# Kernel tuning notes

Measured on AMD Instinct MI355X. Metric: run time of the kernel, lower is better.

The kernel has to match this reference:

```python
import math
import jax
import jax.numpy as jnp
from jax import lax

D_MODEL = 2048
BATCH = 2
SEQ = 4096
DEPTH = 4

GRID_W = 64
CTX_LEN = 256
N_MIXERS = 3
N_LAYERS_A = (DEPTH + 2) // N_MIXERS
N_LAYERS_B = (DEPTH + 1) // N_MIXERS
N_LAYERS_C = DEPTH // N_MIXERS
N_MOD = 9
D_FF = 5632
RMS_EPS = 1e-6
NEG_INF = -1e30
CHUNK = 128
A_WIDTH = D_MODEL
A_GROUPS = 16
A_GROUP_DIM = A_WIDTH // A_GROUPS
N_HEADS = 16
HEAD_DIM = D_MODEL // N_HEADS
WIN_H = 8
WIN_W = 16
C_WIDTH = D_MODEL
C_GROUP = 16
C_GROUPS = C_WIDTH // C_GROUP
C_STATE = 64
DT_MIN = 1e-3
DT_MAX = 1e-1


def _rms_norm(x, gain):
    xf = x.astype(jnp.float32)
    xf = xf * lax.rsqrt(jnp.mean(xf * xf, axis=-1, keepdims=True) + RMS_EPS)
    return (xf * gain.astype(jnp.float32)).astype(x.dtype)


def _adaln(cond, w, b):
    m = jax.nn.silu(cond) @ w + b
    return m.reshape(cond.shape[0], N_MOD, D_MODEL)


def _sublayer_in(h, gain, mod, s):
    shift = mod[:, 3 * s, None, :]
    scale = mod[:, 3 * s + 1, None, :]
    return _rms_norm(h, gain) * (1.0 + scale) + shift


def _sublayer_gate(mod, s):
    return mod[:, 3 * s + 2, None, :]


def _swiglu(x, w_gu, w_down):
    g, u = jnp.split(x @ w_gu, 2, axis=-1)
    return (jax.nn.silu(g) * u) @ w_down


def _chunk_gmlp(x, w_in, v_gain, w_s, b_s, w_out):
    bsz, length, _ = x.shape
    u, v = jnp.split(jax.nn.gelu(x @ w_in), 2, axis=-1)
    v = _rms_norm(v, v_gain).reshape(bsz, length // CHUNK, CHUNK, A_GROUPS, A_GROUP_DIM)
    s = jnp.einsum("gpq,bnqgc->bnpgc", w_s, v) + b_s.T[None, None, :, :, None]
    return (u * s.reshape(bsz, length, A_WIDTH)) @ w_out


def _nat_project(h, w_qkv, q_gain, k_gain):
    bsz, length, _ = h.shape
    qkv = (h @ w_qkv).reshape(bsz, length, 3, N_HEADS, HEAD_DIM)
    return _rms_norm(qkv[:, :, 0], q_gain), _rms_norm(qkv[:, :, 1], k_gain), qkv[:, :, 2]


def _neighbourhood_attention(h, hc, w_qkv, q_gain, k_gain, rpb, w_out, ctx_out):
    bsz, length, _ = h.shape
    rows = length // GRID_W
    kh = min(WIN_H, rows)
    scale = HEAD_DIM ** -0.5
    q, k, v = _nat_project(h, w_qkv, q_gain, k_gain)
    qc, kc, vc = _nat_project(hc, w_qkv, q_gain, k_gain)
    grid = (bsz, rows, GRID_W, N_HEADS, HEAD_DIM)
    q, k, v = q.reshape(grid), k.reshape(grid), v.reshape(grid)
    qcol = jnp.arange(GRID_W)[:, None]
    kcol = jnp.arange(GRID_W)[None, :]
    cstart = jnp.clip(qcol - WIN_W // 2, 0, GRID_W - WIN_W)
    col_valid = (kcol >= cstart) & (kcol < cstart + WIN_W)
    dc_idx = jnp.clip(kcol - qcol, 1 - WIN_W, WIN_W - 1) + (WIN_W - 1)
    n_win = kh * GRID_W

    def row_block(r):
        rstart = jnp.clip(r - kh // 2, 0, rows - kh)
        q_r = lax.dynamic_index_in_dim(q, r, axis=1, keepdims=False)
        k_r = lax.dynamic_slice_in_dim(k, rstart, kh, axis=1)
        v_r = lax.dynamic_slice_in_dim(v, rstart, kh, axis=1)
        dr_idx = rstart + jnp.arange(kh) - r + (WIN_H - 1)
        bias = rpb[:, dr_idx[None, :, None], dc_idx[:, None, :]]
        s_win = jnp.einsum("bqhd,bjkhd->bhqjk", q_r, k_r, preferred_element_type=jnp.float32) * scale
        s_win = jnp.where(col_valid[:, None, :], s_win + bias, NEG_INF)
        s_ctx = jnp.einsum("bqhd,bchd->bhqc", q_r, kc, preferred_element_type=jnp.float32) * scale
        p = jax.nn.softmax(jnp.concatenate([s_win.reshape(bsz, N_HEADS, GRID_W, n_win), s_ctx], axis=-1), axis=-1)
        p_win = p[..., :n_win].reshape(bsz, N_HEADS, GRID_W, kh, GRID_W).astype(v.dtype)
        p_ctx = p[..., n_win:].astype(vc.dtype)
        return jnp.einsum("bhqjk,bjkhd->bqhd", p_win, v_r) + jnp.einsum("bhqc,bchd->bqhd", p_ctx, vc)

    o = lax.map(row_block, jnp.arange(rows))
    y = jnp.moveaxis(o, 0, 1).reshape(bsz, length, D_MODEL) @ w_out
    y_ctx = None
    if ctx_out:
        s = jnp.einsum("bqhd,bkhd->bhqk", qc, kc, preferred_element_type=jnp.float32) * scale
        p = jax.nn.softmax(s, axis=-1).astype(vc.dtype)
        y_ctx = jnp.einsum("bhqk,bkhd->bqhd", p, vc).reshape(bsz, hc.shape[1], D_MODEL) @ w_out
    return y, y_ctx


def _ssm_combine(e1, e2):
    a1, b1 = e1
    a2, b2 = e2
    return a1 * a2, a2 * b1 + b2


def _s5_direction(u, uc, a_re, a_im, log_dt, b_re, b_im, c_re, c_im, reverse, ctx_out):
    f32 = jnp.float32
    lam = lax.complex(a_re.astype(f32), a_im.astype(f32))
    dt = jnp.exp(log_dt.astype(f32))[:, None]
    a_bar = jnp.exp(lam * dt)
    b_bar = ((a_bar - 1.0) / lam)[..., None] * lax.complex(b_re.astype(f32), b_im.astype(f32))
    b_bar_re, b_bar_im = jnp.real(b_bar), jnp.imag(b_bar)
    c_re32, c_im32 = c_re.astype(f32), c_im.astype(f32)

    def drive(w):
        wg = w.astype(f32).reshape(w.shape[0], w.shape[1], C_GROUPS, C_GROUP)
        return lax.complex(jnp.einsum("gpc,blgc->blgp", b_bar_re, wg),
                           jnp.einsum("gpc,blgc->blgp", b_bar_im, wg))

    def scan(bu):
        a = jnp.broadcast_to(a_bar, (1,) + bu.shape[1:])
        return lax.associative_scan(_ssm_combine, (a, bu), reverse=reverse, axis=1)[1]

    def readout(hs):
        y = (jnp.einsum("gcp,blgp->blgc", c_re32, jnp.real(hs))
             - jnp.einsum("gcp,blgp->blgc", c_im32, jnp.imag(hs)))
        return y.reshape(hs.shape[0], hs.shape[1], C_WIDTH)

    hs_ctx = scan(drive(uc))
    h0 = hs_ctx[:, 0] if reverse else hs_ctx[:, -1]
    start = -1 if reverse else 0
    bu = drive(u).at[:, start].add(a_bar * h0)
    y = readout(scan(bu))
    y_ctx = readout(hs_ctx) if ctx_out else None
    return y, y_ctx


def _glu(y, w_glu):
    a, g = jnp.split(jax.nn.gelu(y) @ w_glu, 2, axis=-1)
    return a * jax.nn.sigmoid(g)


def _s5_mixer(h, hc, w_in, a_re, a_im, log_dt, b_re, b_im, c_re, c_im, d_skip, w_glu, ctx_out):
    u = h @ w_in
    uc = hc @ w_in
    y = d_skip * u.astype(jnp.float32)
    y_ctx = d_skip * uc.astype(jnp.float32) if ctx_out else None
    for di, rev in enumerate((False, True)):
        yd, yd_ctx = _s5_direction(u, uc, a_re[di], a_im[di], log_dt[di], b_re[di], b_im[di],
                                   c_re[di], c_im[di], rev, ctx_out)
        y = y + yd
        if ctx_out:
            y_ctx = y_ctx + yd_ctx
    out_ctx = _glu(y_ctx, w_glu) if ctx_out else None
    return _glu(y, w_glu), out_ctx


def setup_inputs(seed: int = 0) -> dict:
    key = jax.random.key(seed)
    ks = iter(jax.random.split(key, 40))
    f32 = jnp.float32

    def nrm(shape, s):
        return jax.random.normal(next(ks), shape, f32) * s

    D = D_MODEL
    n_idx = jnp.arange(C_STATE, dtype=f32)
    return {
        "x": nrm((BATCH, SEQ, D), 1.0),
        "c": nrm((BATCH, D), 1.0),
        "ctx": nrm((BATCH, CTX_LEN, D), 1.0),
        "c_ctx": nrm((D,), 1.0),
        "w_ada": nrm((DEPTH, D, N_MOD * D), 0.5 * D ** -0.5),
        "b_ada": nrm((DEPTH, N_MOD * D), 0.02),
        "norm_g": 1.0 + nrm((DEPTH, 3, D), 0.02),
        "ffn_w_gu": nrm((DEPTH, 2, D, 2 * D_FF), D ** -0.5),
        "ffn_w_down": nrm((DEPTH, 2, D_FF, D), D_FF ** -0.5),
        "a_w_in": nrm((N_LAYERS_A, D, 2 * A_WIDTH), D ** -0.5),
        "a_v_gain": 1.0 + nrm((N_LAYERS_A, A_WIDTH), 0.02),
        "a_w_s": nrm((N_LAYERS_A, A_GROUPS, CHUNK, CHUNK), CHUNK ** -0.5),
        "a_b_s": nrm((N_LAYERS_A, A_GROUPS, CHUNK), 0.02),
        "a_w_out": nrm((N_LAYERS_A, A_WIDTH, D), A_WIDTH ** -0.5),
        "b_w_qkv": nrm((N_LAYERS_B, D, 3 * D), D ** -0.5),
        "b_q_gain": 1.0 + nrm((N_LAYERS_B, HEAD_DIM), 0.02),
        "b_k_gain": 1.0 + nrm((N_LAYERS_B, HEAD_DIM), 0.02),
        "b_rpb": nrm((N_LAYERS_B, N_HEADS, 2 * WIN_H - 1, 2 * WIN_W - 1), 0.02),
        "b_w_out": nrm((N_LAYERS_B, D, D), D ** -0.5),
        "c_w_in": nrm((N_LAYERS_C, D, C_WIDTH), D ** -0.5),
        "c_a_re": -0.5 + nrm((N_LAYERS_C, 2, C_GROUPS, C_STATE), 0.01),
        "c_a_im": math.pi * n_idx + nrm((N_LAYERS_C, 2, C_GROUPS, C_STATE), 0.01),
        "c_log_dt": jax.random.uniform(next(ks), (N_LAYERS_C, 2, C_GROUPS), f32,
                                       minval=math.log(DT_MIN), maxval=math.log(DT_MAX)),
        "c_b_re": nrm((N_LAYERS_C, 2, C_GROUPS, C_STATE, C_GROUP), (2 * C_GROUP) ** -0.5),
        "c_b_im": nrm((N_LAYERS_C, 2, C_GROUPS, C_STATE, C_GROUP), (2 * C_GROUP) ** -0.5),
        "c_c_re": nrm((N_LAYERS_C, 2, C_GROUPS, C_GROUP, C_STATE), (2 * C_STATE) ** -0.5),
        "c_c_im": nrm((N_LAYERS_C, 2, C_GROUPS, C_GROUP, C_STATE), (2 * C_STATE) ** -0.5),
        "c_d": nrm((N_LAYERS_C, C_WIDTH), 1.0),
        "c_w_glu": nrm((N_LAYERS_C, C_WIDTH, 2 * D), C_WIDTH ** -0.5),
    }


def reference(x, c, ctx, c_ctx, w_ada, b_ada, norm_g, ffn_w_gu, ffn_w_down,
              a_w_in, a_v_gain, a_w_s, a_b_s, a_w_out,
              b_w_qkv, b_q_gain, b_k_gain, b_rpb, b_w_out,
              c_w_in, c_a_re, c_a_im, c_log_dt, c_b_re, c_b_im, c_c_re, c_c_im, c_d, c_w_glu):
    h, hc = x, ctx
    for i in range(DEPTH):
        kind = i % N_MIXERS
        j = i // N_MIXERS
        last = i == DEPTH - 1
        ctx_in = (not last) or kind != 0
        ctx_out = not last
        mod = _adaln(c, w_ada[i], b_ada[i])
        mod_c = _adaln(c_ctx[None], w_ada[i], b_ada[i])

        h = h + 0.5 * _sublayer_gate(mod, 0) * _swiglu(_sublayer_in(h, norm_g[i, 0], mod, 0),
                                                       ffn_w_gu[i, 0], ffn_w_down[i, 0])
        if ctx_in:
            hc = hc + 0.5 * _sublayer_gate(mod_c, 0) * _swiglu(_sublayer_in(hc, norm_g[i, 0], mod_c, 0),
                                                               ffn_w_gu[i, 0], ffn_w_down[i, 0])
        xin = _sublayer_in(h, norm_g[i, 1], mod, 1)
        if kind == 0:
            y = _chunk_gmlp(xin, a_w_in[j], a_v_gain[j], a_w_s[j], a_b_s[j], a_w_out[j])
            y_c = None
            if ctx_out:
                xin_c = _sublayer_in(hc, norm_g[i, 1], mod_c, 1)
                y_c = _chunk_gmlp(xin_c, a_w_in[j], a_v_gain[j], a_w_s[j], a_b_s[j], a_w_out[j])
        elif kind == 1:
            xin_c = _sublayer_in(hc, norm_g[i, 1], mod_c, 1)
            y, y_c = _neighbourhood_attention(xin, xin_c, b_w_qkv[j], b_q_gain[j], b_k_gain[j],
                                              b_rpb[j], b_w_out[j], ctx_out)
        else:
            xin_c = _sublayer_in(hc, norm_g[i, 1], mod_c, 1)
            y, y_c = _s5_mixer(xin, xin_c, c_w_in[j], c_a_re[j], c_a_im[j], c_log_dt[j],
                               c_b_re[j], c_b_im[j], c_c_re[j], c_c_im[j], c_d[j], c_w_glu[j], ctx_out)
        h = h + _sublayer_gate(mod, 1) * y
        h = h + 0.5 * _sublayer_gate(mod, 2) * _swiglu(_sublayer_in(h, norm_g[i, 2], mod, 2),
                                                       ffn_w_gu[i, 1], ffn_w_down[i, 1])
        if ctx_out:
            hc = hc + _sublayer_gate(mod_c, 1) * y_c
            hc = hc + 0.5 * _sublayer_gate(mod_c, 2) * _swiglu(_sublayer_in(hc, norm_g[i, 2], mod_c, 2),
                                                               ffn_w_gu[i, 1], ffn_w_down[i, 1])
    return h
```

## Files before the change

kernel.hip:

```cpp
#include <hip/hip_runtime.h>
#include <cstdio>
#include <cstdint>
namespace pg8 {
#define PG8_LAS __attribute__((address_space(3)))
typedef unsigned short bf16_t;
typedef short bf16x8 __attribute__((ext_vector_type(8)));
typedef float f32x4 __attribute__((ext_vector_type(4)));
typedef unsigned u32x4 __attribute__((ext_vector_type(4)));
constexpr int BM = 256, BK = 64, HALF = 128, HTB = HALF * BK * 2  , STAGE_BYTES = 8 * HTB, NXCD = 8, WGM = 8;

__host__ __device__ __forceinline__ int lds_byte(int r, int c) { const int st = (r >> 4) * 2 + (c >> 5), rr = r & 15, cc = c & 31, ob = rr * 64 + cc * 2; return st * 1024 + (ob ^ (((ob >> 9) & 1) << 5)); }
__host__ __device__ __forceinline__ void stage_rc(int b, int& R, int& C) { const int st = b / 1024, sb = b % 1024, swz = sb ^ (((sb >> 9) & 1) << 5); R = (st >> 1) * 16 + swz / 64; C = (st & 1) * 32 + (swz % 64) / 2; }
__host__ __device__ __forceinline__ int perm32(int rho) { const int n = rho >> 4, i = rho & 15; return 8 * (i >> 2) + 4 * n + (i & 3); }

struct Unit { int pm, pn, kt0, nkt, part; };
struct Gemm { const bf16_t* A; const bf16_t* Bt; int M, N, K; };

struct StaticOrder {
    int nM, nN, nwg, G, c, nkt;
    __host__ __device__ void init(int M, int N, int K, int G_, int c_) { nM = M / BM; nN = N / BM; nwg = nM * nN; G = G_; c = c_; nkt = K / BK; }
    __host__ __device__ bool next(int i, Unit& u) const {
        const long L = (long)i * G + c; if (L >= nwg) return false;
        int wgid = (int)L; { const int q = nwg / NXCD, r = nwg % NXCD, xcd = wgid % NXCD, off = wgid / NXCD; wgid = (xcd < r ? xcd * (q + 1) : r * (q + 1) + (xcd - r) * q) + off; }
        const int nig = WGM * nN, gid = wgid / nig, fm = gid * WGM, gsz = (nM - fm) < WGM ? (nM - fm) : WGM;
// ... 369 lines not shown
constexpr size_t WS_BQKV = 857 * MiB, WS_BWO = 881 * MiB, WS_CWIN = 889 * MiB, WS_CGLU = 897 * MiB, WS_END = 977 * MiB;
constexpr int CW_BAR = 4096, BAR_STRIDE = 3584;
static_assert((CW_BAR + 48 * BAR_STRIDE) * 4 <= (int)MiB, "ctl");
constexpr int LDS_BYTES = 147456;
constexpr int MISC_OFF = 131072 + 320;

__device__ __forceinline__ float bf2f(unsigned short b) { return __uint_as_float(((unsigned)b) << 16); }
__device__ __forceinline__ unsigned pk_bf16(float lo, float hi) { return pg8::cvt_pk_bf16(lo, hi); }
__device__ __forceinline__ unsigned pk_bf16_m(float lo, float hi) { unsigned r; asm volatile("v_cvt_pk_bf16_f32 %0, %1, %2\n\ts_nop 1" : "=v"(r) : "v"(lo), "v"(hi)); return r; }
__device__ __forceinline__ float wave_sum(float v) {
#pragma unroll
    for (int o = 1; o < 64; o <<= 1) v += __shfl_xor(v, o);
    return v;
}

#define OPAQUE_V(x) asm volatile("" : "+v"(x))
struct Args { const float* in[29]; float* out; unsigned char* ws; int ph_lo, ph_hi, li, pad; };

__device__ __forceinline__ void tr_item(const float* W, int K, int N, bf16* WT, int nh, int item, LAS float* scr, int lane) {
    const int nblk = N / 32, kb = item / nblk, nb = item - kb * nblk, k0 = 64 * kb, n0 = 32 * nb;
    int drow0 = n0; if (nh) { const int half = n0 >= nh ? 1 : 0, c = n0 - half * nh; drow0 = 256 * (c >> 7) + 128 * half + (c & 127); }
    const float* src = W + (size_t)k0 * N + n0 + (lane & 31) + (size_t)(lane >> 5) * N;
#pragma unroll 8
    for (int i = 0; i < 32; ++i) scr[(2 * i + (lane >> 5)) * 33 + (lane & 31)] = src[(size_t)(2 * i) * N];
    LDS_WAIT(); asm volatile("" ::: "memory");
    const int c = lane & 7;
#pragma unroll
    for (int j = 0; j < 4; ++j) { const int n = (lane >> 3) + 8 * j; const LAS float* s = scr + (8 * c) * 33 + n;
        v4u o; o.x = pk_bf16(s[0 * 33], s[1 * 33]); o.y = pk_bf16(s[2 * 33], s[3 * 33]); o.z = pk_bf16(s[4 * 33], s[5 * 33]); o.w = pk_bf16(s[6 * 33], s[7 * 33]);
        *(v4u*)(WT + (size_t)(drow0 + n) * K + k0 + 8 * c) = o; }
    LDS_WAIT(); asm volatile("" ::: "memory");
}
__device__ __forceinline__ void p0_prologue(const Args& a, LAS unsigned char* lds, int gw, int NGW, int tid, int lane, int wave, int it0) {
    OPAQUE_V(tid); OPAQUE_V(lane);
    LAS float* sl = (LAS float*)(lds + 73728);
    for (int i = tid; i < 3 * 2048; i += NTHR) { const float v = i < 4096 ? a.in[1][i] : a.in[3][i - 4096]; sl[i] = v / (1.0f + __expf(-v)); }
    __syncthreads();
    LAS float* scr = (LAS float*)(lds + wave * 8704);
    unsigned char* ws = a.ws;
    constexpr int I_ADA = 4 * 72 * 16, I_GU = 32 * 352, I_DN = 88 * 64, I_AIN = 32 * 128, I_SQ = 32 * 64, I_QKV = 32 * 192, I_WS = 256, I_HC = 256;
    constexpr int NITEMS = I_ADA + 8 * I_GU + 8 * I_DN + 2 * I_AIN + 2 * I_SQ + I_QKV + I_SQ + I_SQ + I_AIN + I_WS + I_HC;
    for (int it = gw + it0; it < NITEMS; it += NGW) {
        int r = it;
        if (r < I_ADA) {
            const int layer = r / 1152, rr = r - layer * 1152, cb = rr >> 4, ks = rr & 15, n0 = cb * 256 + lane * 4, k0 = ks * 128;
            const float* Wp = a.in[4] + (size_t)layer * 2048 * MODW + (size_t)k0 * MODW + n0;
            v4f a0 = {0.f, 0.f, 0.f, 0.f}, a1 = a0, a2 = a0;
#pragma unroll 8
            for (int k = 0; k < 128; ++k) { const v4f w = *(const v4f*)(Wp + (size_t)k * MODW); a0 += w * sl[k0 + k]; a1 += w * sl[2048 + k0 + k]; a2 += w * sl[4096 + k0 + k]; }
            if (ks == 0) { const v4f bv = *(const v4f*)(a.in[5] + (size_t)layer * MODW + n0); a0 += bv; a1 += bv; a2 += bv; }
            float* mp = (float*)(ws + WS_MOD) + (size_t)layer * 3 * MODW + n0;
#pragma unroll
            for (int j = 0; j < 4; ++j) { unsafeAtomicAdd(mp + j, a0[j]); unsafeAtomicAdd(mp + MODW + j, a1[j]); unsafeAtomicAdd(mp + 2 * MODW + j, a2[j]); }
            continue; }
        r -= I_ADA;
        if (r < 8 * I_GU) { const int f = r / I_GU; tr_item(a.in[7] + (size_t)f * 2048 * 11264, 2048, 11264, (bf16*)(ws + WS_WGU) + (size_t)f * 11264 * 2048, 5632, r - f * I_GU, scr, lane); continue; } r -= 8 * I_GU;
        if (r < 8 * I_DN) { const int f = r / I_DN; tr_item(a.in[8] + (size_t)f * 5632 * 2048, 5632, 2048, (bf16*)(ws + WS_WDN) + (size_t)f * 2048 * 5632, 0, r - f * I_DN, scr, lane); continue; } r -= 8 * I_DN;
        if (r < 2 * I_AIN) { const int j = r / I_AIN; tr_item(a.in[9] + (size_t)j * 2048 * 4096, 2048, 4096, (bf16*)(ws + WS_AWIN) + (size_t)j * 4096 * 2048, 0, r - j * I_AIN, scr, lane); continue; } r -= 2 * I_AIN;
        if (r < 2 * I_SQ) { const int j = r / I_SQ; tr_item(a.in[13] + (size_t)j * 2048 * 2048, 2048, 2048, (bf16*)(ws + WS_AWOUT) + (size_t)j * 2048 * 2048, 0, r - j * I_SQ, scr, lane); continue; } r -= 2 * I_SQ;
        if (r < I_QKV) { tr_item(a.in[14], 2048, 6144, (bf16*)(ws + WS_BQKV), 0, r, scr, lane); continue; } r -= I_QKV;
        if (r < I_SQ) { tr_item(a.in[18], 2048, 2048, (bf16*)(ws + WS_BWO), 0, r, scr, lane); continue; } r -= I_SQ;
        if (r < I_SQ) { tr_item(a.in[19], 2048, 2048, (bf16*)(ws + WS_CWIN), 0, r, scr, lane); continue; } r -= I_SQ;
        if (r < I_AIN) { tr_item(a.in[28], 2048, 4096, (bf16*)(ws + WS_CGLU), 2048, r, scr, lane); continue; } r -= I_AIN;
        if (r >= I_WS) { r -= I_WS; const v4f* s = (const v4f*)(a.in[2] + (size_t)r * 4096) + lane; v4f* d = (v4f*)((float*)(ws + WS_HC) + (size_t)r * 4096) + lane;
#pragma unroll
          for (int j = 0; j < 16; ++j) d[64 * j] = s[64 * j];
          continue; }
        { const float* s = a.in[11] + (size_t)r * 2048 + lane * 4; bf16* d = (bf16*)(ws + WS_AWS) + (size_t)r * 2048 + lane * 4;
#pragma unroll
          for (int j = 0; j < 8; ++j) { const v4f v = *(const v4f*)(s + 256 * j); v2u o; o.x = pk_bf16(v[0], v[1]); o.y = pk_bf16(v[2], v[3]); *(v2u*)(d + 256 * j) = o; } }
    }
}

__device__ __forceinline__ void ctx_rows(float* hctx, const float* slab, const float* gain, const float* modl, int s, bf16* xn, LAS unsigned char* lds, int blk, int G, int tid, int lane, int wave) {
    LAS float* red = (LAS float*)(lds + 131072 + 1024);
    const v4f* sh = (const v4f*)(modl + 2 * MODW + (3 * s) * D) + tid; const v4f* sc = sh + D / 4; const v4f gn = ((const v4f*)gain)[tid];
    for (int cr = blk; cr < MC; cr += G) {
        v4f* xr = (v4f*)(hctx + (size_t)cr * D) + tid;
        v4f v = *xr;
        if (slab) { v4f pv[KSPLIT];
#pragma unroll
            for (int sl = 0; sl < KSPLIT; ++sl) pv[sl] = ((const v4f*)(slab + ((size_t)sl * MC + cr) * D))[tid];
#pragma unroll
            for (int sl = 0; sl < KSPLIT; ++sl) v += pv[sl];
            *xr = v; }
        const float ss = wave_sum((v[0] * v[0] + v[1] * v[1]) + (v[2] * v[2] + v[3] * v[3]));
        __syncthreads();
        if (lane == 0) red[wave] = ss;
        __syncthreads();
        float tot = 0.f;
#pragma unroll
        for (int w = 0; w < NWAVES; ++w) tot += red[w];
        const float r = rsqrtf(tot * (1.0f / D) + RMS_EPS);
        const v4f y = v * r * gn * (*sc + 1.0f) + *sh; v2u w2; w2.x = pk_bf16(y[0], y[1]); w2.y = pk_bf16(y[2], y[3]);
        ((v2u*)(xn + (size_t)(ML + cr) * D))[tid] = w2;
    }
}
__device__ __forceinline__ void norm_phase(const float* hlat, float* hctx, const float* slab, const float* gain, const float* modl, int s, bf16* xn, int M, LAS unsigned char* lds, int blk, int G, int gw, int NGW, int tid, int lane, int wave) {
    OPAQUE_V(lane); OPAQUE_V(tid);
    for (int row = gw; row < ML; row += NGW) {
        const int cls = row >> 12;
        const v4f* xr = (const v4f*)(hlat + (size_t)row * D) + lane;
        const v4f* sh = (const v4f*)(modl + cls * MODW + (3 * s) * D) + lane; const v4f* sc = sh + D / 4; const v4f* gn = (const v4f*)gain + lane;
        v4f v[8]; float ss = 0.f;
#pragma unroll
        for (int j = 0; j < 8; ++j) { v[j] = xr[64 * j]; ss += (v[j][0] * v[j][0] + v[j][1] * v[j][1]) + (v[j][2] * v[j][2] + v[j][3] * v[j][3]); }
        const float r = rsqrtf(wave_sum(ss) * (1.0f / D) + RMS_EPS);
        v2u* o = (v2u*)(xn + (size_t)row * D) + lane;
#pragma unroll
        for (int j = 0; j < 8; ++j) { const v4f y = v[j] * r * gn[64 * j] * (sc[64 * j] + 1.0f) + sh[64 * j]; v2u w; w.x = pk_bf16(y[0], y[1]); w.y = pk_bf16(y[2], y[3]); o[64 * j] = w; }
    }
    if (M > ML) ctx_rows(hctx, slab, gain, modl, s, xn, lds, blk, G, tid, lane, wave);
}

__device__ __forceinline__ void spatial_phase(const bf16* uv, const float* vss, const bf16* wsb, const float* vgain, const float* bsg, bf16* su, int nchunk,
                                              LAS unsigned char* lds, int gw, int NGW, int lane, int wave) {
    OPAQUE_V(lane);
    LAS float* rq = (LAS float*)(lds + wave * 512);
    const int h = lane >> 5, r32 = lane & 31;
    for (int item = gw; item < nchunk * 64; item += NGW) {
        const int cb = item & 3, g = (item >> 2) & 15, ch = item >> 6, row0 = ch * 128;
        rq[lane] = rsqrtf(vss[row0 + lane] * (1.0f / D) + RMS_EPS); rq[64 + lane] = rsqrtf(vss[row0 + 64 + lane] * (1.0f / D) + RMS_EPS);
        const bf16* vp = uv + (size_t)row0 * 4096 + 2048 + 128 * g + 32 * cb + r32 + (size_t)(8 * h) * 4096;
        unsigned short raw[64];
#pragma unroll
        for (int s = 0; s < 8; ++s)
#pragma unroll
            for (int j = 0; j < 8; ++j) raw[8 * s + j] = vp[(size_t)(16 * s + j) * 4096];
        LDS_WAIT(); asm volatile("" ::: "memory");
        b8 Af[8];
#pragma unroll
        for (int s = 0; s < 8; ++s) { const v4f q0 = *(const LAS v4f*)(rq + 16 * s + 8 * h), q1 = *(const LAS v4f*)(rq + 16 * s + 8 * h + 4);
            v4u w; w.x = pk_bf16_m(bf2f(raw[8 * s + 0]) * q0[0], bf2f(raw[8 * s + 1]) * q0[1]); w.y = pk_bf16_m(bf2f(raw[8 * s + 2]) * q0[2], bf2f(raw[8 * s + 3]) * q0[3]);
            w.z = pk_bf16_m(bf2f(raw[8 * s + 4]) * q1[0], bf2f(raw[8 * s + 5]) * q1[1]); w.w = pk_bf16_m(bf2f(raw[8 * s + 6]) * q1[2], bf2f(raw[8 * s + 7]) * q1[3]); Af[s] = __builtin_bit_cast(b8, w); }
        v16f acc[4];
#pragma unroll
        for (int pb = 0; pb < 4; ++pb) {
#pragma unroll
            for (int i = 0; i < 16; ++i) acc[pb][i] = 0.f;
            const bf16* wp = wsb + ((size_t)g * 128 + 32 * pb + r32) * 128 + 8 * h;
#pragma unroll
            for (int s = 0; s < 8; ++s) { const b8 Bf = *(const b8*)(wp + 16 * s); acc[pb] = MFMA32(Af[s], Bf, acc[pb]); } }
#pragma unroll
        for (int pb = 0; pb < 4; ++pb) { const int p = 32 * pb + r32; const float bsp = bsg[g * 128 + p]; const size_t row = (size_t)(row0 + p);
#pragma unroll
            for (int i4 = 0; i4 < 4; ++i4) { const int cc = 128 * g + 32 * cb + 8 * i4 + 4 * h; const v4f vg = *(const v4f*)(vgain + cc);
                const v2u uu = *(const v2u*)(uv + row * 4096 + cc);
                const float u0 = __uint_as_float(uu.x << 16), u1 = __uint_as_float(uu.x & 0xffff0000u), u2 = __uint_as_float(uu.y << 16), u3 = __uint_as_float(uu.y & 0xffff0000u);
                v2u w; w.x = pk_bf16(u0 * (acc[pb][4 * i4 + 0] * vg[0] + bsp), u1 * (acc[pb][4 * i4 + 1] * vg[1] + bsp)); w.y = pk_bf16(u2 * (acc[pb][4 * i4 + 2] * vg[2] + bsp), u3 * (acc[pb][4 * i4 + 3] * vg[3] + bsp));
                *(v2u*)(su + row * D + cc) = w; } }
    }
}

__device__ __forceinline__ void attn_phase(const bf16* qkv, const float* qkss, const float* qgain, const float* kgain, const float* rpb, bf16* o, int gw, int NGW, int lane) {
    OPAQUE_V(lane);
    const int h = lane >> 5, r32 = lane & 31;
    constexpr int NU_LAT = 2 * 16 * 64 * 2, NU_CTX = 2 * 16 * 8;
    for (int wu = gw; wu < NU_LAT + NU_CTX; wu += NGW) {
        const bool lat = wu < NU_LAT;
        int b, hd, qrow, r = 0, qh = 0, rstart = 0;
        if (lat) { qh = wu & 1; r = (wu >> 1) & 63; hd = (wu >> 7) & 15; b = wu >> 11; qrow = b * 4096 + r * 64 + 32 * qh + r32; rstart = r - 4 < 0 ? 0 : (r - 4 > 56 ? 56 : r - 4); }
        else { const int w = wu - NU_LAT; hd = (w >> 3) & 15; b = w >> 7; qrow = ML + b * 256 + 32 * (w & 7) + r32; }
        const float rqv = rsqrtf(qkss[(size_t)hd * MT + qrow] * (1.0f / 128.0f) + RMS_EPS) * 0.08838834764831845f;
        const bf16* qp = qkv + (size_t)qrow * 6144 + 128 * hd + 8 * h;
        b8 Qf[8];
#pragma unroll
        for (int s = 0; s < 8; ++s) { const v4u raw = *(const v4u*)(qp + 16 * s); const int d0 = 16 * s + 8 * h;
            const v4f g0 = *(const v4f*)(qgain + d0), g1 = *(const v4f*)(qgain + d0 + 4), k0 = *(const v4f*)(kgain + d0), k1 = *(const v4f*)(kgain + d0 + 4);
            v4u w;
            w.x = pk_bf16_m(__uint_as_float(raw.x << 16) * rqv * g0[0] * k0[0], __uint_as_float(raw.x & 0xffff0000u) * rqv * g0[1] * k0[1]);
            w.y = pk_bf16_m(__uint_as_float(raw.y << 16) * rqv * g0[2] * k0[2], __uint_as_float(raw.y & 0xffff0000u) * rqv * g0[3] * k0[3]);
            w.z = pk_bf16_m(__uint_as_float(raw.z << 16) * rqv * g1[0] * k1[0], __uint_as_float(raw.z & 0xffff0000u) * rqv * g1[1] * k1[1]);
            w.w = pk_bf16_m(__uint_as_float(raw.w << 16) * rqv * g1[2] * k1[2], __uint_as_float(raw.w & 0xffff0000u) * rqv * g1[3] * k1[3]);
            Qf[s] = __builtin_bit_cast(b8, w); }
        v16f Oacc[4];
#pragma unroll
        for (int db = 0; db < 4; ++db)
#pragma unroll
            for (int i = 0; i < 16; ++i) Oacc[db][i] = 0.f;
        float lsum = 0.f;
        const int ntile = lat ? 24 : 8, qc = 32 * qh + r32, cstart = qc - 8 < 0 ? 0 : (qc - 8 > 48 ? 48 : qc - 8);
        for (int kt = 0; kt < ntile; ++kt) {
            const bool win = lat && kt < 16;
            const int krow0 = win ? b * 4096 + 64 * rstart + 32 * kt : ML + b * 256 + 32 * (lat ? kt - 16 : kt);
            const bf16* kp = qkv + (size_t)(krow0 + r32) * 6144 + 2048 + 128 * hd + 8 * h;
            v16f sacc;
#pragma unroll
            for (int i = 0; i < 16; ++i) sacc[i] = 0.f;
#pragma unroll
            for (int s = 0; s < 8; ++s) { const b8 Kf = *(const b8*)(kp + 16 * s); sacc = MFMA32(Kf, Qf[s], sacc); }
            const float* rkp = qkss + (size_t)(16 + hd) * MT + krow0 + 4 * h;
            const float* bp = rpb + (size_t)(hd * 15 + (rstart + (kt >> 1) - r + 7)) * 31 + 15 - qc + 32 * (kt & 1);
            float p[16];
#pragma unroll
            for (int i4 = 0; i4 < 4; ++i4) { const v4f rk = *(const v4f*)(rkp + 8 * i4);
#pragma unroll
                for (int j = 0; j < 4; ++j) { const int key = 8 * i4 + 4 * h + j; const float sc = sacc[4 * i4 + j] * rsqrtf(rk[j] * (1.0f / 128.0f) + RMS_EPS);
                    float pv;
                    if (win) { const int kc = 32 * (kt & 1) + key; const bool valid = (unsigned)(kc - cstart) < 16u; const float bias = valid ? bp[key] : 0.f; pv = valid ? __expf(sc + bias) : 0.f; }
                    else pv = __expf(sc);
                    p[4 * i4 + j] = pv; lsum += pv; } }
            const bf16* vp = qkv + (size_t)krow0 * 6144 + 4096 + 128 * hd + r32;
#pragma unroll
            for (int s2 = 0; s2 < 2; ++s2) {
                v4u pw; pw.x = pk_bf16_m(p[8 * s2 + 0], p[8 * s2 + 1]); pw.y = pk_bf16_m(p[8 * s2 + 2], p[8 * s2 + 3]); pw.z = pk_bf16_m(p[8 * s2 + 4], p[8 * s2 + 5]); pw.w = pk_bf16_m(p[8 * s2 + 6], p[8 * s2 + 7]);
                const b8 Pf = __builtin_bit_cast(b8, pw);
#pragma unroll
                for (int db = 0; db < 4; ++db) { b8 Vf;
#pragma unroll
                    for (int j = 0; j < 8; ++j) { const int key = 16 * s2 + 8 * (j >> 2) + 4 * h + (j & 3); Vf[j] = (short)vp[(size_t)key * 6144 + 32 * db]; }
                    Oacc[db] = MFMA32(Vf, Pf, Oacc[db]); } }
        }
        lsum += __shfl_xor(lsum, 32);
        const float inv = 1.0f / lsum;
        bf16* op = o + (size_t)qrow * D + 128 * hd + 4 * h;
#pragma unroll
        for (int db = 0; db < 4; ++db)
#pragma unroll
            for (int i4 = 0; i4 < 4; ++i4) { v2u w; w.x = pk_bf16(Oacc[db][4 * i4 + 0] * inv, Oacc[db][4 * i4 + 1] * inv); w.y = pk_bf16(Oacc[db][4 * i4 + 2] * inv, Oacc[db][4 * i4 + 3] * inv);
                *(v2u*)(op + 32 * db + 8 * i4) = w; }
    }
}

__device__ __forceinline__ void scan_phase(const bf16* ub, const float* a_re, const float* a_im, const float* log_dt, const float* b_re, const float* b_im, const float* c_re, const float* c_im,
                                           float* ybuf, LAS unsigned char* lds, int blk, int G, int wave, int lane) {
    OPAQUE_V(lane);
    if (wave >= 2) return;
    LAS float* BU = (LAS float*)(lds + wave * 32768);
    LAS unsigned char* HS = lds + wave * 32768 + 16384;
    LAS unsigned short* BB = (LAS unsigned short*)(lds + wave * 32768 + 16384 + 8704);
    const int h = lane >> 5, r32 = lane & 31, p = lane, ch = lane & 15, l4 = lane >> 4;
    for (int chain = blk * 2 + wave; chain < 512; chain += 2 * G) {
        const int dir = chain & 1, g = (chain >> 1) & 127, b = chain >> 8, dg = dir * 128 + g;
        const float lr = a_re[(size_t)dg * 64 + p], li = a_im[(size_t)dg * 64 + p], dt = expf(log_dt[dg]);
        const float er = expf(lr * dt), ar = er * cosf(li * dt), ai = er * sinf(li * dt);
        { const float nr = ar - 1.0f, ni = ai, den = 1.0f / (lr * lr + li * li), cr = (nr * lr + ni * li) * den, ci = (ni * lr - nr * li) * den;
          const float* brp = b_re + ((size_t)dg * 64 + p) * 16; const float* bip = b_im + ((size_t)dg * 64 + p) * 16;
#pragma unroll
          for (int c4 = 0; c4 < 4; ++c4) { const v4f br = *(const v4f*)(brp + 4 * c4), bi = *(const v4f*)(bip + 4 * c4);
              v2u wr_, wi_; wr_.x = pk_bf16(cr * br[0] - ci * bi[0], cr * br[1] - ci * bi[1]); wr_.y = pk_bf16(cr * br[2] - ci * bi[2], cr * br[3] - ci * bi[3]);
              wi_.x = pk_bf16(cr * bi[0] + ci * br[0], cr * bi[1] + ci * br[1]); wi_.y = pk_bf16(cr * bi[2] + ci * br[2], cr * bi[3] + ci * br[3]);
              *(LAS v2u*)(BB + (p * 2 + 0) * 16 + 4 * c4) = wr_; *(LAS v2u*)(BB + (p * 2 + 1) * 16 + 4 * c4) = wi_; } }
        LDS_WAIT(); asm volatile("" ::: "memory");
        b8 Bf[4];
#pragma unroll
        for (int cb = 0; cb < 4; ++cb) Bf[cb] = *(const LAS b8*)(BB + ((16 * cb + (r32 >> 1)) * 2 + (r32 & 1)) * 16 + 8 * h);
        b8 Cf[4];
#pragma unroll
        for (int ks = 0; ks < 4; ++ks) { const v4f cre = *(const v4f*)(c_re + ((size_t)dg * 16 + ch) * 64 + 16 * ks + 4 * l4), cim = *(const v4f*)(c_im + ((size_t)dg * 16 + ch) * 64 + 16 * ks + 4 * l4);
            v4u w; w.x = pk_bf16_m(cre[0], -cim[0]); w.y = pk_bf16_m(cre[1], -cim[1]); w.z = pk_bf16_m(cre[2], -cim[2]); w.w = pk_bf16_m(cre[3], -cim[3]); Cf[ks] = __builtin_bit_cast(b8, w); }
        float hr = 0.f, hi = 0.f;
        for (int bi_ = 0; bi_ < 136; ++bi_) {
            int rb, sg;
            if (dir == 0) { rb = bi_ < 8 ? ML + b * 256 + 32 * bi_ : b * 4096 + 32 * (bi_ - 8); sg = 1; }
            else { rb = bi_ < 8 ? ML + b * 256 + 255 - 32 * bi_ : b * 4096 + 4095 - 32 * (bi_ - 8); sg = -1; }
            const b8 Uf = *(const b8*)(ub + (size_t)(rb + sg * r32) * D + 16 * g + 8 * h);
#pragma unroll
            for (int cb = 0; cb < 4; ++cb) { v16f z;
#pragma unroll
                for (int i = 0; i < 16; ++i) z[i] = 0.f;
                const v16f dacc = MFMA32(Uf, Bf[cb], z);
#pragma unroll
                for (int i = 0; i < 16; ++i) BU[((i & 3) + 8 * (i >> 2) + 4 * h) * 128 + 32 * cb + r32] = dacc[i]; }
            LDS_WAIT(); asm volatile("" ::: "memory");
            v2f bu[32];
#pragma unroll
            for (int i = 0; i < 32; ++i) bu[i] = *(const LAS v2f*)(BU + i * 128 + 2 * p);
#pragma unroll
            for (int i = 0; i < 32; ++i) { const float nr = ar * hr - ai * hi + bu[i][0], ni = ar * hi + ai * hr + bu[i][1]; hr = nr; hi = ni;
                *(LAS unsigned*)(HS + i * 272 + 4 * p) = pk_bf16(hr, hi); }
            LDS_WAIT(); asm volatile("" ::: "memory");
#pragma unroll
            for (int tb = 0; tb < 2; ++tb) { v4f ya = {0.f, 0.f, 0.f, 0.f};
#pragma unroll
                for (int ks = 0; ks < 4; ++ks) { const b8 Hf = *(const LAS b8*)(HS + (16 * tb + ch) * 272 + (32 * ks + 8 * l4) * 2); ya = MFMA16(Cf[ks], Hf, ya); }
                const int row = rb + sg * (16 * tb + ch);
                *(v4f*)(ybuf + ((size_t)dir * MT + row) * D + 16 * g + 4 * l4) = ya; }
        }
    }
}
__device__ __forceinline__ void s5post_phase(const bf16* ub, const float* ybuf, const float* cd, bf16* xg, int M, int gw, int NGW, int lane) {
    OPAQUE_V(lane);
    for (int row = gw; row < M; row += NGW) {
        const v2u* up = (const v2u*)(ub + (size_t)row * D) + lane; const v4f* yf = (const v4f*)(ybuf + (size_t)row * D) + lane; const v4f* yr = (const v4f*)(ybuf + ((size_t)MT + row) * D) + lane;
        const v4f* dp = (const v4f*)cd + lane; v2u* o = (v2u*)(xg + (size_t)row * D) + lane;
#pragma unroll
        for (int j = 0; j < 8; ++j) { const v2u uu = up[64 * j]; const v4f d = dp[64 * j], a = yf[64 * j], c = yr[64 * j];
            const float y0 = d[0] * __uint_as_float(uu.x << 16) + a[0] + c[0], y1 = d[1] * __uint_as_float(uu.x & 0xffff0000u) + a[1] + c[1];
            const float y2 = d[2] * __uint_as_float(uu.y << 16) + a[2] + c[2], y3 = d[3] * __uint_as_float(uu.y & 0xffff0000u) + a[3] + c[3];
            v2u w; w.x = pk_bf16(pg8::fgelu(y0), pg8::fgelu(y1)); w.y = pk_bf16(pg8::fgelu(y2), pg8::fgelu(y3)); o[64 * j] = w; }
    }
}

__global__ void __launch_bounds__(NTHR, 2) fwd_kernel(Args a) {
    extern __shared__ __attribute__((aligned(16))) unsigned char lds_raw[];
    LAS unsigned char* lds = (LAS unsigned char*)lds_raw;
    volatile LAS unsigned* MISC = (volatile LAS unsigned*)(lds + MISC_OFF);
    const int tid = threadIdx.x, lane = tid & 63, wave = __builtin_amdgcn_readfirstlane(tid >> 6);
    const int G = gridDim.x, bx = blockIdx.x, vcu = (G % 8 == 0) ? (bx % 8) * (G / 8) + bx / 8 : bx;
    const int gw = vcu * NWAVES + wave, NGW = G * NWAVES;
    for (int u = tid; u < (LDS_BYTES - 131072) / 4; u += NTHR) ((LAS unsigned*)(lds + 131072))[u] = 0u;
    __syncthreads();
    unsigned char* ws = a.ws;
    XcdBarrier bar = xcd_barrier_post((unsigned*)(ws + WS_CTL) + CW_BAR + a.li * BAR_STRIDE, MISC + 8);
    const int lo = a.ph_lo, hi = a.ph_hi;
    int pc = 0;
#define PH_IN (lo <= pc && pc < hi)
#define PH_END() do { if (pc + 1 < hi) { xcd_barrier(bar); for (int pb_ = 0; pb_ < PROBE_BAR; ++pb_) xcd_barrier(bar); } } while (0)
    float* mod = (float*)(ws + WS_MOD); float* hc = (float*)(ws + WS_HC);
    bf16* xn = (bf16*)(ws + WS_XN); bf16* act = (bf16*)(ws + WS_ACT); float* ybuf = (float*)(ws + WS_Y);
    float* vss = (float*)(ws + WS_VSS); float* qkss = (float*)(ws + WS_QKSS); float* slab = (float*)(ws + WS_SLAB);
    bool pend = false;

    if (PH_IN) { p0_prologue(a, lds, gw, NGW, tid, lane, wave, 0); for (int rp = 0; rp < PROBE_P0; ++rp) { xcd_barrier(bar); p0_prologue(a, lds, gw, NGW, tid, lane, wave, 3 * NGW); } PH_END(); } ++pc;

    for (int f = 0; f < 8; ++f) {
        const int layer = f >> 1, sub = f & 1, kind = layer % 3, M = (layer == 3) ? ML : MT;
        const float* modl = mod + (size_t)layer * 3 * MODW;
        const float* hin_l = (f == 0) ? a.in[0] : (const float*)a.out;
        if (PH_IN) { norm_phase(hin_l, hc, pend ? slab : nullptr, a.in[6] + (size_t)(layer * 3 + 2 * sub) * D, modl, 2 * sub, xn, M, lds, bx, G, gw, NGW, tid, lane, wave);
            for (int rp = 0; rp < PROBE_NORM; ++rp) { xcd_barrier(bar); norm_phase(hin_l, hc, nullptr, a.in[6] + (size_t)(layer * 3 + 2 * sub) * D, modl, 2 * sub, xn, M, lds, bx, G, gw, NGW, tid, lane, wave); } PH_END(); } ++pc; pend = false;
        if (PH_IN) { pg8::Gemm g{xn, (const bf16*)(ws + WS_WGU) + (size_t)f * 11264 * 2048, M, 11264, 2048}; pg8::StaticOrder S; S.init(M, 11264, 2048, G, bx);
            pg8::EpiSwiglu E{act, DFF}; for (int rp = 0; rp <= PROBE_GU; ++rp) { if (rp) xcd_barrier(bar); pg8::gemm_phase<pg8::EpiSwiglu, pg8::StaticOrder, true, true>(lds, g, S, E); } PH_END(); } ++pc;
        if (PH_IN) { pg8::Gemm g{act, (const bf16*)(ws + WS_WDN) + (size_t)f * 2048 * 5632, M, 2048, DFF}; pg8::SplitOrder S; S.init(2048, DFF, G, bx, KSPLIT, M > ML);
            pg8::EpiRes E{hin_l, hc, a.out, hc, modl + (6 * sub + 2) * D, slab, 0.5f};
            for (int rp = 0; rp < PROBE_DOWN; ++rp) { pg8::EpiRes E2{hin_l, hc, ybuf, ybuf, modl + (6 * sub + 2) * D, ybuf + 17 * 1024 * 1024, 0.5f}; pg8::gemm_phase<pg8::EpiRes, pg8::SplitOrder, true, true>(lds, g, S, E2); xcd_barrier(bar); }
            pg8::gemm_phase<pg8::EpiRes, pg8::SplitOrder, true, true>(lds, g, S, E); PH_END(); } ++pc; pend = M > ML;
        if (sub == 0) {
            const int j = layer / 3;
            if (PH_IN) { norm_phase(a.out, hc, pend ? slab : nullptr, a.in[6] + (size_t)(layer * 3 + 1) * D, modl, 1, xn, M, lds, bx, G, gw, NGW, tid, lane, wave); PH_END(); } ++pc; pend = false;
            if (kind == 0) {
                if (PH_IN) { pg8::Gemm g{xn, (const bf16*)(ws + WS_AWIN) + (size_t)j * 4096 * 2048, M, 4096, 2048}; pg8::StaticOrder S; S.init(M, 4096, 2048, G, bx);
                    pg8::EpiBf<1> E{act, 4096, vss + (size_t)j * MT}; pg8::gemm_phase<pg8::EpiBf<1>, pg8::StaticOrder, true, true>(lds, g, S, E); PH_END(); } ++pc;
                if (PH_IN) { for (int rp = 0; rp <= PROBE_SPAT; ++rp) spatial_phase(act, vss + (size_t)j * MT, (const bf16*)(ws + WS_AWS) + (size_t)j * 16 * 128 * 128, a.in[10] + (size_t)j * D, a.in[12] + (size_t)j * 16 * 128, xn, M / 128, lds, gw, NGW, lane, wave); PH_END(); } ++pc;
            } else if (kind == 1) {
                if (PH_IN) { pg8::Gemm g{xn, (const bf16*)(ws + WS_BQKV), M, 6144, 2048}; pg8::StaticOrder S; S.init(M, 6144, 2048, G, bx);
                    pg8::EpiBf<2> E{act, 6144, qkss}; pg8::gemm_phase<pg8::EpiBf<2>, pg8::StaticOrder, true, true>(lds, g, S, E); PH_END(); } ++pc;
                if (PH_IN) { for (int rp = 0; rp <= PROBE_ATTN; ++rp) attn_phase(act, qkss, a.in[15], a.in[16], a.in[17], xn, gw, NGW, lane); PH_END(); } ++pc;
            } else {
                if (PH_IN) { pg8::Gemm g{xn, (const bf16*)(ws + WS_CWIN), M, 2048, 2048}; pg8::StaticOrder S; S.init(M, 2048, 2048, G, bx);
                    pg8::EpiBf<0> E{act, 2048, nullptr}; pg8::gemm_phase<pg8::EpiBf<0>, pg8::StaticOrder, true, true>(lds, g, S, E); PH_END(); } ++pc;
                if (PH_IN) { for (int rp = 0; rp <= PROBE_SCAN; ++rp) scan_phase(act, a.in[20], a.in[21], a.in[22], a.in[23], a.in[24], a.in[25], a.in[26], ybuf, lds, bx, G, wave, lane); PH_END(); } ++pc;
                if (PH_IN) { s5post_phase(act, ybuf, a.in[27], xn, M, gw, NGW, lane); PH_END(); } ++pc;
            }
            if (kind != 2) {
                if (PH_IN) { const bf16* wo = kind == 0 ? (const bf16*)(ws + WS_AWOUT) + (size_t)j * 2048 * 2048 : (const bf16*)(ws + WS_BWO);
                    pg8::Gemm g{xn, wo, M, 2048, 2048}; pg8::SplitOrder S; S.init(2048, 2048, G, bx, KSPLIT, M > ML);
                    pg8::EpiRes E{a.out, hc, a.out, hc, modl + 5 * D, slab, 1.0f}; pg8::gemm_phase<pg8::EpiRes, pg8::SplitOrder, true, true>(lds, g, S, E); PH_END(); } ++pc; pend = M > ML;
            } else {
                if (PH_IN) { pg8::Gemm g{xn, (const bf16*)(ws + WS_CGLU), M, 4096, 2048}; pg8::StaticOrder S; S.init(M, 4096, 2048, G, bx);
                    pg8::EpiGluRes E{a.out, hc, a.out, hc, modl + 5 * D}; pg8::gemm_phase<pg8::EpiGluRes, pg8::StaticOrder, true, true>(lds, g, S, E); PH_END(); } ++pc;
            }
        }
    }
#undef PH_IN
#undef PH_END
}

extern "C" void kernel_launch(void* const* d_in, const int* in_sizes, int n_in, void* d_out, int out_size, void* d_ws, size_t ws_size, hipStream_t stream) {
    static int grid = 0;
    if (grid == 0) {
        if (n_in != 29 || out_size != ML * D || ws_size < WS_END) { fprintf(stderr, "kernel_launch: unexpected shapes (n_in %d out %d ws %zu)\n", n_in, out_size, ws_size); grid = -1; return; }
        int dev = 0, cus = 0, per_cu = 0;
        if (hipGetDevice(&dev) != hipSuccess || hipDeviceGetAttribute(&cus, hipDeviceAttributeMultiprocessorCount, dev) != hipSuccess) { grid = -1; return; }
        if (hipFuncSetAttribute((const void*)fwd_kernel, hipFuncAttributeMaxDynamicSharedMemorySize, LDS_BYTES) != hipSuccess) { fprintf(stderr, "kernel_launch: hipFuncSetAttribute failed\n"); grid = -1; return; }
        if (hipOccupancyMaxActiveBlocksPerMultiprocessor(&per_cu, (const void*)fwd_kernel, NTHR, LDS_BYTES) != hipSuccess || per_cu < 1) fprintf(stderr, "kernel_launch: occupancy query says %d blocks per CU\n", per_cu);
        (void)hipGetLastError();
        grid = cus;
    }
    if (grid < 0) return;
    if (hipMemsetAsync(d_ws, 0, ZERO_BYTES, stream) != hipSuccess) { fprintf(stderr, "kernel_launch: memset failed\n"); return; }
    Args a{};
    for (int i = 0; i < 29; ++i) a.in[i] = (const float*)d_in[i];
    a.out = (float*)d_out; a.ws = (unsigned char*)d_ws; a.pad = 0;
#if MK_ONE_LAUNCH
    a.ph_lo = 0; a.ph_hi = NPHASES; a.li = 0;
    hipLaunchKernelGGL(fwd_kernel, dim3(grid), dim3(NTHR), LDS_BYTES, stream, a);
#else
    for (int k = 0; k < NPHASES; ++k) { a.ph_lo = k; a.ph_hi = k + 1; a.li = k;
        hipLaunchKernelGGL(fwd_kernel, dim3(grid), dim3(NTHR), LDS_BYTES, stream, a); }
#endif
    const hipError_t le = hipPeekAtLastError();
    if (le != hipSuccess) fprintf(stderr, "kernel_launch: launch failed: %s\n", hipGetErrorName(le));
}
```

Before: 6.590 ms.

## Share K/V tiles across waves via double-buffered LDS in neighbourhood attention

Attention work units become per-block groups of 4 grid rows (8 waves), which cooperatively load the union of K/V key tiles into double-buffered LDS with the K RMS-norm applied once at staging. V fragments are read with transposing LDS loads instead of scattered strided global reads, and the per-head relative-position bias is cached in LDS. Each wave skips tiles outside its own window. This cuts redundant global K/V traffic across neighbouring query rows, at the cost of block-wide barriers every tile and extra tiles loaded that some waves do not use.

```diff
diff --git a/kernel.hip b/kernel.hip
--- a/kernel.hip
+++ b/kernel.hip
@@ -545,15 +545,24 @@
     }
 }
 
-__device__ __forceinline__ void attn_phase(const bf16* qkv, const float* qkss, const float* qgain, const float* kgain, const float* rpb, bf16* o, int gw, int NGW, int lane) {
-    OPAQUE_V(lane);
-    const int h = lane >> 5, r32 = lane & 31;
-    constexpr int NU_LAT = 2 * 16 * 64 * 2, NU_CTX = 2 * 16 * 8;
-    for (int wu = gw; wu < NU_LAT + NU_CTX; wu += NGW) {
-        const bool lat = wu < NU_LAT;
-        int b, hd, qrow, r = 0, qh = 0, rstart = 0;
-        if (lat) { qh = wu & 1; r = (wu >> 1) & 63; hd = (wu >> 7) & 15; b = wu >> 11; qrow = b * 4096 + r * 64 + 32 * qh + r32; rstart = r - 4 < 0 ? 0 : (r - 4 > 56 ? 56 : r - 4); }
-        else { const int w = wu - NU_LAT; hd = (w >> 3) & 15; b = w >> 7; qrow = ML + b * 256 + 32 * (w & 7) + r32; }
+typedef short s16x4 __attribute__((ext_vector_type(4)));
+__device__ __forceinline__ void attn_phase(const bf16* qkv, const float* qkss, const float* qgain, const float* kgain, const float* rpb, bf16* o, LAS unsigned char* lds, int vcu, int G, int tid, int lane, int wave) {
+    OPAQUE_V(lane); OPAQUE_V(tid);
+    const int h = lane >> 5, r32 = lane & 31, i16 = lane & 15, blk16 = (lane >> 4) & 1, tq = i16 >> 2, tp = i16 & 3;
+    constexpr int KP = 272, VP = 288, STAGE = 32 * KP + 32 * VP, BIAS_OFF = 2 * STAGE;
+    constexpr int NG_LAT = 2 * 16 * 16, NG_CTX = 32;
+    const int skey = tid >> 4, schunk = tid & 15;
+    LAS float* biasl = (LAS float*)(lds + BIAS_OFF);
+    for (int grp = vcu; grp < NG_LAT + NG_CTX; grp += G) {
+        const bool lat = grp < NG_LAT;
+        int b, hd, r0 = 0;
+        if (lat) { r0 = (grp & 15) * 4; hd = (grp >> 4) & 15; b = grp >> 8; } else { const int w = grp - NG_LAT; hd = w & 15; b = w >> 4; }
+        int qrow, r = 0, qh = 0, rstart = 0, gr0 = 0, nwin = 0;
+        if (lat) { r = r0 + (wave >> 1); qh = wave & 1; qrow = b * 4096 + r * 64 + 32 * qh + r32; rstart = r - 4 < 0 ? 0 : (r - 4 > 56 ? 56 : r - 4);
+            gr0 = r0 - 4 < 0 ? 0 : (r0 - 4 > 56 ? 56 : r0 - 4); const int gl = r0 - 1 < 0 ? 0 : (r0 - 1 > 56 ? 56 : r0 - 1); nwin = 2 * (gl + 7 - gr0 + 1); }
+        else qrow = ML + b * 256 + 32 * wave + r32;
+        const int nt = nwin + 8;
+        if (tid < 465) biasl[tid] = rpb[hd * 465 + tid];
         const float rqv = rsqrtf(qkss[(size_t)hd * MT + qrow] * (1.0f / 128.0f) + RMS_EPS) * 0.08838834764831845f;
         const bf16* qp = qkv + (size_t)qrow * 6144 + 128 * hd + 8 * h;
         b8 Qf[8];
@@ -572,38 +581,52 @@
 #pragma unroll
             for (int i = 0; i < 16; ++i) Oacc[db][i] = 0.f;
         float lsum = 0.f;
-        const int ntile = lat ? 24 : 8, qc = 32 * qh + r32, cstart = qc - 8 < 0 ? 0 : (qc - 8 > 48 ? 48 : qc - 8);
-        for (int kt = 0; kt < ntile; ++kt) {
-            const bool win = lat && kt < 16;
-            const int krow0 = win ? b * 4096 + 64 * rstart + 32 * kt : ML + b * 256 + 32 * (lat ? kt - 16 : kt);
-            const bf16* kp = qkv + (size_t)(krow0 + r32) * 6144 + 2048 + 128 * hd + 8 * h;
-            v16f sacc;
-#pragma unroll
-            for (int i = 0; i < 16; ++i) sacc[i] = 0.f;
-#pragma unroll
-            for (int s = 0; s < 8; ++s) { const b8 Kf = *(const b8*)(kp + 16 * s); sacc = MFMA32(Kf, Qf[s], sacc); }
-            const float* rkp = qkss + (size_t)(16 + hd) * MT + krow0 + 4 * h;
-            const float* bp = rpb + (size_t)(hd * 15 + (rstart + (kt >> 1) - r + 7)) * 31 + 15 - qc + 32 * (kt & 1);
-            float p[16];
-#pragma unroll
-            for (int i4 = 0; i4 < 4; ++i4) { const v4f rk = *(const v4f*)(rkp + 8 * i4);
-#pragma unroll
-                for (int j = 0; j < 4; ++j) { const int key = 8 * i4 + 4 * h + j; const float sc = sacc[4 * i4 + j] * rsqrtf(rk[j] * (1.0f / 128.0f) + RMS_EPS);
-                    float pv;
-                    if (win) { const int kc = 32 * (kt & 1) + key; const bool valid = (unsigned)(kc - cstart) < 16u; const float bias = valid ? bp[key] : 0.f; pv = valid ? __expf(sc + bias) : 0.f; }
-                    else pv = __expf(sc);
-                    p[4 * i4 + j] = pv; lsum += pv; } }
-            const bf16* vp = qkv + (size_t)krow0 * 6144 + 4096 + 128 * hd + r32;
-#pragma unroll
-            for (int s2 = 0; s2 < 2; ++s2) {
-                v4u pw; pw.x = pk_bf16_m(p[8 * s2 + 0], p[8 * s2 + 1]); pw.y = pk_bf16_m(p[8 * s2 + 2], p[8 * s2 + 3]); pw.z = pk_bf16_m(p[8 * s2 + 4], p[8 * s2 + 5]); pw.w = pk_bf16_m(p[8 * s2 + 6], p[8 * s2 + 7]);
-                const b8 Pf = __builtin_bit_cast(b8, pw);
-#pragma unroll
-                for (int db = 0; db < 4; ++db) { b8 Vf;
-#pragma unroll
-                    for (int j = 0; j < 8; ++j) { const int key = 16 * s2 + 8 * (j >> 2) + 4 * h + (j & 3); Vf[j] = (short)vp[(size_t)key * 6144 + 32 * db]; }
-                    Oacc[db] = MFMA32(Vf, Pf, Oacc[db]); } }
+        const int qc = 32 * qh + r32, cstart = qc - 8 < 0 ? 0 : (qc - 8 > 48 ? 48 : qc - 8);
+        v4u kreg, vreg; float rkreg;
+#define ATT_KROW0(t) ((t) < nwin ? b * 4096 + 64 * gr0 + 32 * (t) : ML + b * 256 + 32 * ((t) - nwin))
+#define ATT_LOAD(t) do { const size_t gro_ = (size_t)(ATT_KROW0(t) + skey); kreg = *(const v4u*)(qkv + gro_ * 6144 + 2048 + 128 * hd + 8 * schunk); vreg = *(const v4u*)(qkv + gro_ * 6144 + 4096 + 128 * hd + 8 * schunk); \
+            rkreg = qkss[(size_t)(16 + hd) * MT + gro_]; } while (0)
+#define ATT_STORE(buf) do { const float rk_ = rsqrtf(rkreg * (1.0f / 128.0f) + RMS_EPS); v4u kw_; \
+            kw_.x = pk_bf16(__uint_as_float(kreg.x << 16) * rk_, __uint_as_float(kreg.x & 0xffff0000u) * rk_); kw_.y = pk_bf16(__uint_as_float(kreg.y << 16) * rk_, __uint_as_float(kreg.y & 0xffff0000u) * rk_); \
+            kw_.z = pk_bf16(__uint_as_float(kreg.z << 16) * rk_, __uint_as_float(kreg.z & 0xffff0000u) * rk_); kw_.w = pk_bf16(__uint_as_float(kreg.w << 16) * rk_, __uint_as_float(kreg.w & 0xffff0000u) * rk_); \
+            *(LAS v4u*)(lds + (buf) * STAGE + skey * KP + schunk * 16) = kw_; *(LAS v4u*)(lds + (buf) * STAGE + 32 * KP + skey * VP + schunk * 16) = vreg; } while (0)
+        ATT_LOAD(0); ATT_STORE(0);
+        __syncthreads();
+        for (int t = 0; t < nt; ++t) {
+            if (t + 1 < nt) ATT_LOAD(t + 1);
+            const bool win = t < nwin; const int gr = gr0 + (t >> 1);
+            if (!win || (gr >= rstart && gr < rstart + 8)) {
+                LAS unsigned char* Kl = lds + (t & 1) * STAGE; LAS unsigned char* Vl = Kl + 32 * KP;
+                v16f sacc;
+#pragma unroll
+                for (int i = 0; i < 16; ++i) sacc[i] = 0.f;
+#pragma unroll
+                for (int s = 0; s < 8; ++s) { const b8 Kf = *(const LAS b8*)(Kl + r32 * KP + (16 * s + 8 * h) * 2); sacc = MFMA32(Kf, Qf[s], sacc); }
+                float p[16];
+                if (win) { const LAS float* bp = biasl + (gr - r + 7) * 31 + 15 - qc + 32 * (t & 1);
+#pragma unroll
+                    for (int i = 0; i < 16; ++i) { const int key = (i & 3) + 8 * (i >> 2) + 4 * h, kc = 32 * (t & 1) + key; const bool valid = (unsigned)(kc - cstart) < 16u;
+                        const float pv = valid ? __expf(sacc[i] + bp[valid ? key : 0]) : 0.f; p[i] = pv; lsum += pv; } }
+                else {
+#pragma unroll
+                    for (int i = 0; i < 16; ++i) { const float pv = __expf(sacc[i]); p[i] = pv; lsum += pv; } }
+#pragma unroll
+                for (int s2 = 0; s2 < 2; ++s2) {
+                    v4u pw; pw.x = pk_bf16_m(p[8 * s2 + 0], p[8 * s2 + 1]); pw.y = pk_bf16_m(p[8 * s2 + 2], p[8 * s2 + 3]); pw.z = pk_bf16_m(p[8 * s2 + 4], p[8 * s2 + 5]); pw.w = pk_bf16_m(p[8 * s2 + 6], p[8 * s2 + 7]);
+                    const b8 Pf = __builtin_bit_cast(b8, pw);
+                    const LAS unsigned char* vb = Vl + (16 * s2 + 4 * h + tq) * VP + (16 * blk16 + 4 * tp) * 2;
+#pragma unroll
+                    for (int db = 0; db < 4; ++db) {
+                        const s16x4 lo = __builtin_amdgcn_ds_read_tr16_b64_v4i16((LAS s16x4*)(vb + 64 * db)), hi = __builtin_amdgcn_ds_read_tr16_b64_v4i16((LAS s16x4*)(vb + 8 * VP + 64 * db));
+                        const b8 Vf = __builtin_shufflevector(lo, hi, 0, 1, 2, 3, 4, 5, 6, 7);
+                        Oacc[db] = MFMA32(Vf, Pf, Oacc[db]); } }
+            }
+            if (t + 1 < nt) ATT_STORE((t + 1) & 1);
+            __syncthreads();
         }
+#undef ATT_KROW0
+#undef ATT_LOAD
+#undef ATT_STORE
         lsum += __shfl_xor(lsum, 32);
         const float inv = 1.0f / lsum;
         bf16* op = o + (size_t)qrow * D + 128 * hd + 4 * h;
@@ -729,7 +752,7 @@
             } else if (kind == 1) {
                 if (PH_IN) { pg8::Gemm g{xn, (const bf16*)(ws + WS_BQKV), M, 6144, 2048}; pg8::StaticOrder S; S.init(M, 6144, 2048, G, bx);
                     pg8::EpiBf<2> E{act, 6144, qkss}; pg8::gemm_phase<pg8::EpiBf<2>, pg8::StaticOrder, true, true>(lds, g, S, E); PH_END(); } ++pc;
-                if (PH_IN) { for (int rp = 0; rp <= PROBE_ATTN; ++rp) attn_phase(act, qkss, a.in[15], a.in[16], a.in[17], xn, gw, NGW, lane); PH_END(); } ++pc;
+                if (PH_IN) { for (int rp = 0; rp <= PROBE_ATTN; ++rp) attn_phase(act, qkss, a.in[15], a.in[16], a.in[17], xn, lds, vcu, G, tid, lane, wave); PH_END(); } ++pc;
             } else {
                 if (PH_IN) { pg8::Gemm g{xn, (const bf16*)(ws + WS_CWIN), M, 2048, 2048}; pg8::StaticOrder S; S.init(M, 2048, 2048, G, bx);
                     pg8::EpiBf<0> E{act, 2048, nullptr}; pg8::gemm_phase<pg8::EpiBf<0>, pg8::StaticOrder, true, true>(lds, g, S, E); PH_END(); } ++pc;
```

After: 6.431 ms. -2.4%, faster.
